# Optimization experiments

Hardware: AMD Instinct MI355X
Metric: run time of the kernel (lower is better)

Reference implementation:

```python
import jax, jax.numpy as jnp
from jax import lax

D_MODEL = 1024
BATCH = 8
SEQ = 2048
DEPTH = 1
DEC_BATCH = 16
DEC_SEQ = 16
PAST_LEN = 2048

CHUNK = 64
EPS = 1e-6
LRU_WIDTH = 512
LRU_BLOCKS = 8
LRU_BLOCK_DIM = LRU_WIDTH // LRU_BLOCKS
CONV_W = 4
LRU_C = 8.0
N_HEADS = 8
N_KV_HEADS = 2
HEAD_DIM = 64
GQ = N_HEADS // N_KV_HEADS
ATTN_WIDTH = N_HEADS * HEAD_DIM
KV_WIDTH = N_KV_HEADS * HEAD_DIM
WINDOW = 128
WINDOW_CHUNKS = WINDOW // CHUNK
MIX_WIDTH = LRU_WIDTH + ATTN_WIDTH
IN_WIDTH = 2 * LRU_WIDTH + ATTN_WIDTH + 2 * KV_WIDTH
PEER_HEADS = 8
N_KEYS = 128
N_EXPERTS = N_KEYS * N_KEYS
PEER_TOPK = 16
D_QUERY = 256
D_HALF = D_QUERY // 2
PEER_BLOCK = 128


def rmsnorm(x, g):
    xf = x.astype(jnp.float32)
    xf = xf * lax.rsqrt(jnp.mean(xf * xf, axis=-1, keepdims=True) + EPS)
    return xf.astype(x.dtype) * g


def project_inputs(xn, w_in, q_g, k_g):
    B, T, _ = xn.shape
    z = xn @ w_in
    o1 = LRU_WIDTH
    o2 = o1 + LRU_WIDTH
    o3 = o2 + ATTN_WIDTH
    o4 = o3 + KV_WIDTH
    u = z[..., :o1]
    gate = z[..., o1:o2]
    q = rmsnorm(z[..., o2:o3].reshape(B, T, N_HEADS, HEAD_DIM), q_g)
    k = rmsnorm(z[..., o3:o4].reshape(B, T, N_KV_HEADS, HEAD_DIM), k_g)
    v = z[..., o4:].reshape(B, T, N_KV_HEADS, HEAD_DIM)
    return u, gate, q, k, v


def causal_conv(u, buf, w, b):
    T = u.shape[1]
    full = jnp.concatenate([buf, u], axis=1)
    out = b + sum(full[:, j:j + T] * w[j] for j in range(CONV_W))
    return out, full[:, -(CONV_W - 1):]


def rg_lru(xc, h0, wa, ba, wi, bi, lam):
    B, T, _ = xc.shape
    xb = xc.reshape(B, T, LRU_BLOCKS, LRU_BLOCK_DIM)
    r = jax.nn.sigmoid(jnp.einsum('btnd,nde->btne', xb, wa).reshape(B, T, LRU_WIDTH) + ba)
    ig = jax.nn.sigmoid(jnp.einsum('btnd,nde->btne', xb, wi).reshape(B, T, LRU_WIDTH) + bi)
    log_a = -LRU_C * r.astype(jnp.float32) * jax.nn.softplus(-lam.astype(jnp.float32))
    a = jnp.exp(log_a)
    drive = jnp.sqrt(-jnp.expm1(2.0 * log_a)) * (ig * xc).astype(jnp.float32)

    def combine(lhs, rhs):
        return (lhs[0] * rhs[0], rhs[0] * lhs[1] + rhs[1])

    a_cum, h = lax.associative_scan(combine, (a, drive), axis=1)
    h = h + a_cum * h0.astype(jnp.float32)[:, None, :]
    return h.astype(xc.dtype), h[:, -1].astype(h0.dtype)


def recurrent_group(u, gate, conv_buf, h0, conv_w, conv_b, wa, ba, wi, bi, lam):
    xc, new_buf = causal_conv(u, conv_buf, conv_w, conv_b)
    h, h_last = rg_lru(xc, h0, wa, ba, wi, bi, lam)
    return h * jax.nn.gelu(gate), new_buf, h_last


def sink_softmax(s, sink_b):
    m = jnp.maximum(jnp.max(s, axis=-1, keepdims=True), sink_b)
    p = jnp.exp(s - m)
    return p / (jnp.sum(p, axis=-1, keepdims=True) + jnp.exp(sink_b - m))


def attention_prompt(q, k, v, sinks):
    B, S = q.shape[:2]
    NC = S // CHUNK
    KB = (WINDOW_CHUNKS + 1) * CHUNK
    qc = q.reshape(B, NC, CHUNK, N_KV_HEADS, GQ, HEAD_DIM)

    def band(t):
        tc = t.reshape(B, NC, CHUNK, N_KV_HEADS, HEAD_DIM)
        tp = jnp.concatenate([jnp.zeros_like(tc[:, :WINDOW_CHUNKS]), tc], axis=1)
        return jnp.concatenate([tp[:, j:j + NC] for j in range(WINDOW_CHUNKS + 1)], axis=2)

    kb, vb = band(k), band(v)
    key_chunk = jnp.arange(NC)[:, None] - WINDOW_CHUNKS + jnp.arange(KB)[None, :] // CHUNK
    valid = (key_chunk >= 0)[None, :, None, None, None, :]
    s = jnp.einsum('bncgrd,bnkgd->bngrck', qc, kb).astype(jnp.float32) * (HEAD_DIM ** -0.5)
    s = jnp.where(valid, s, -jnp.inf)
    sink_b = sinks.astype(jnp.float32).reshape(N_KV_HEADS, GQ)[None, None, :, :, None, None]
    p = sink_softmax(s, sink_b).astype(v.dtype)
    o = jnp.einsum('bngrck,bnkgd->bncgrd', p, vb).reshape(B, S, ATTN_WIDTH)
    return o, k[:, -WINDOW:], v[:, -WINDOW:]


def attention_sample(q, k, v, cache_k, cache_v, sinks):
    B, T = q.shape[:2]
    kf = jnp.concatenate([cache_k, k], axis=1)
    vf = jnp.concatenate([cache_v, v], axis=1)
    qg = q.reshape(B, T, N_KV_HEADS, GQ, HEAD_DIM)
    s = jnp.einsum('btgrd,bkgd->bgrtk', qg, kf).astype(jnp.float32) * (HEAD_DIM ** -0.5)
    sink_b = sinks.astype(jnp.float32).reshape(N_KV_HEADS, GQ)[None, :, :, None, None]
    p = sink_softmax(s, sink_b).astype(v.dtype)
    o = jnp.einsum('bgrtk,bkgd->btgrd', p, vf).reshape(B, T, ATTN_WIDTH)
    return o, kf[:, -WINDOW:], vf[:, -WINDOW:]


def merge_groups(x, lru_out, attn_out, g_lru, g_attn, w_out):
    cat = jnp.concatenate([rmsnorm(lru_out, g_lru), rmsnorm(attn_out, g_attn)], axis=-1)
    return x + cat @ w_out


def peer(xn, w_query, sub_keys1, sub_keys2, expert_u, expert_v):
    T = xn.shape[0]
    q = (xn @ w_query).reshape(T, PEER_HEADS, 2, D_HALF)
    s1 = jnp.einsum('thd,kd->thk', q[:, :, 0], sub_keys1).astype(jnp.float32)
    s2 = jnp.einsum('thd,kd->thk', q[:, :, 1], sub_keys2).astype(jnp.float32)
    v1, i1 = lax.top_k(s1, PEER_TOPK)
    v2, i2 = lax.top_k(s2, PEER_TOPK)
    cand_s = (v1[..., :, None] + v2[..., None, :]).reshape(T, PEER_HEADS, PEER_TOPK * PEER_TOPK)
    cand_i = (i1[..., :, None] * N_KEYS + i2[..., None, :]).reshape(T, PEER_HEADS, PEER_TOPK * PEER_TOPK)
    top_s, top_pos = lax.top_k(cand_s, PEER_TOPK)
    idx = jnp.take_along_axis(cand_i, top_pos, axis=-1)
    gates = jax.nn.softmax(top_s, axis=-1)
    u = expert_u[idx]
    act = jax.nn.gelu(jnp.einsum('thkd,td->thk', u, xn).astype(jnp.float32))
    return jnp.einsum('thk,thkd->td', (gates * act).astype(xn.dtype), expert_v[idx])


def setup_inputs(seed: int = 0) -> dict:
    key = jax.random.key(seed)
    ks = jax.random.split(key, 32)
    f = jnp.float32
    nrm = lambda k, shape, sc: jax.random.normal(k, shape, f) * sc
    cache_win = min(WINDOW, PAST_LEN)
    a8 = jax.random.uniform(ks[12], (DEPTH, LRU_WIDTH), f, minval=0.9, maxval=0.999)
    a_base = a8 ** (1.0 / LRU_C)
    lam = jnp.log(a_base) - jnp.log1p(-a_base)
    return {
        "x_prompt": nrm(ks[0], (BATCH, SEQ, D_MODEL), 1.0),
        "x_sample": nrm(ks[1], (DEC_BATCH, DEC_SEQ, D_MODEL), 1.0),
        "cache_attn_k": nrm(ks[2], (DEPTH, DEC_BATCH, cache_win, N_KV_HEADS, HEAD_DIM), 1.0),
        "cache_attn_v": nrm(ks[3], (DEPTH, DEC_BATCH, cache_win, N_KV_HEADS, HEAD_DIM), 1.0),
        "state_conv": nrm(ks[4], (DEPTH, DEC_BATCH, CONV_W - 1, LRU_WIDTH), 1.0),
        "state_lru": nrm(ks[5], (DEPTH, DEC_BATCH, LRU_WIDTH), 0.5),
        "ln1_g": 1.0 + nrm(ks[6], (DEPTH, D_MODEL), 0.02),
        "w_in": nrm(ks[7], (DEPTH, D_MODEL, IN_WIDTH), D_MODEL ** -0.5),
        "conv_w": nrm(ks[8], (DEPTH, CONV_W, LRU_WIDTH), CONV_W ** -0.5),
        "conv_b": nrm(ks[9], (DEPTH, LRU_WIDTH), 0.01),
        "lru_wa": nrm(ks[10], (DEPTH, LRU_BLOCKS, LRU_BLOCK_DIM, LRU_BLOCK_DIM), LRU_BLOCK_DIM ** -0.5),
        "lru_ba": nrm(ks[11], (DEPTH, LRU_WIDTH), 0.01),
        "lru_wi": nrm(ks[13], (DEPTH, LRU_BLOCKS, LRU_BLOCK_DIM, LRU_BLOCK_DIM), LRU_BLOCK_DIM ** -0.5),
        "lru_bi": nrm(ks[14], (DEPTH, LRU_WIDTH), 0.01),
        "lru_lambda": lam,
        "q_norm_g": 1.0 + nrm(ks[15], (DEPTH, HEAD_DIM), 0.02),
        "k_norm_g": 1.0 + nrm(ks[16], (DEPTH, HEAD_DIM), 0.02),
        "attn_sinks": nrm(ks[17], (DEPTH, N_HEADS), 0.5),
        "g_lru_out": 1.0 + nrm(ks[18], (DEPTH, LRU_WIDTH), 0.02),
        "g_attn_out": 1.0 + nrm(ks[19], (DEPTH, ATTN_WIDTH), 0.02),
        "w_out": nrm(ks[20], (DEPTH, MIX_WIDTH, D_MODEL), MIX_WIDTH ** -0.5),
        "ln2_g": 1.0 + nrm(ks[21], (DEPTH, D_MODEL), 0.02),
        "peer_w_query": nrm(ks[22], (DEPTH, D_MODEL, PEER_HEADS * D_QUERY), D_MODEL ** -0.5),
        "peer_sub_keys1": nrm(ks[23], (DEPTH, N_KEYS, D_HALF), D_HALF ** -0.5),
        "peer_sub_keys2": nrm(ks[24], (DEPTH, N_KEYS, D_HALF), D_HALF ** -0.5),
        "peer_u": nrm(ks[25], (DEPTH, N_EXPERTS, D_MODEL), D_MODEL ** -0.5),
        "peer_v": nrm(ks[26], (DEPTH, N_EXPERTS, D_MODEL), 0.1),
    }


def reference(x_prompt, x_sample, cache_attn_k, cache_attn_v, state_conv, state_lru,
              ln1_g, w_in, conv_w, conv_b, lru_wa, lru_ba, lru_wi, lru_bi, lru_lambda,
              q_norm_g, k_norm_g, attn_sinks, g_lru_out, g_attn_out, w_out, ln2_g,
              peer_w_query, peer_sub_keys1, peer_sub_keys2, peer_u, peer_v):
    y_p, y_s = x_prompt, x_sample
    Bp, Sp = y_p.shape[:2]
    Bs, Ts = y_s.shape[:2]
    nk_p, nv_p, nc_p, nh_p = [], [], [], []
    nk_s, nv_s, nc_s, nh_s = [], [], [], []
    for l in range(DEPTH):
        lru_args = (conv_w[l], conv_b[l], lru_wa[l], lru_ba[l], lru_wi[l], lru_bi[l], lru_lambda[l])
        peer_args = (peer_w_query[l], peer_sub_keys1[l], peer_sub_keys2[l], peer_u[l], peer_v[l])

        u, gate, q, k, v = project_inputs(rmsnorm(y_p, ln1_g[l]), w_in[l], q_norm_g[l], k_norm_g[l])
        zero_buf = jnp.zeros((Bp, CONV_W - 1, LRU_WIDTH), y_p.dtype)
        zero_h = jnp.zeros((Bp, LRU_WIDTH), y_p.dtype)
        lru_out, cbuf, h_last = recurrent_group(u, gate, zero_buf, zero_h, *lru_args)
        attn_out, kbuf, vbuf = attention_prompt(q, k, v, attn_sinks[l])
        y_p = merge_groups(y_p, lru_out, attn_out, g_lru_out[l], g_attn_out[l], w_out[l])
        xn2 = rmsnorm(y_p, ln2_g[l]).reshape(-1, PEER_BLOCK, D_MODEL)
        ffn = lax.map(lambda blk: peer(blk, *peer_args), xn2)
        y_p = y_p + ffn.reshape(Bp, Sp, D_MODEL)
        nk_p.append(kbuf); nv_p.append(vbuf); nc_p.append(cbuf); nh_p.append(h_last)

        u, gate, q, k, v = project_inputs(rmsnorm(y_s, ln1_g[l]), w_in[l], q_norm_g[l], k_norm_g[l])
        lru_out, cbuf, h_last = recurrent_group(u, gate, state_conv[l], state_lru[l], *lru_args)
        attn_out, kbuf, vbuf = attention_sample(q, k, v, cache_attn_k[l], cache_attn_v[l], attn_sinks[l])
        y_s = merge_groups(y_s, lru_out, attn_out, g_lru_out[l], g_attn_out[l], w_out[l])
        xn2 = rmsnorm(y_s, ln2_g[l]).reshape(Bs * Ts, D_MODEL)
        y_s = y_s + peer(xn2, *peer_args).reshape(Bs, Ts, D_MODEL)
        nk_s.append(kbuf); nv_s.append(vbuf); nc_s.append(cbuf); nh_s.append(h_last)

    return (y_p, y_s,
            jnp.stack(nk_p), jnp.stack(nv_p), jnp.stack(nc_p), jnp.stack(nh_p),
            jnp.stack(nk_s), jnp.stack(nv_s), jnp.stack(nc_s), jnp.stack(nh_s))
```

## Files before the change

kernel.hip:

```cpp
#include <hip/hip_runtime.h>
#include <hip/hip_cooperative_groups.h>
#include <cstdio>
namespace cg = cooperative_groups;

#define DI __device__ __forceinline__
typedef __bf16 bf2_t __attribute__((ext_vector_type(2)));
typedef float fl2_t __attribute__((ext_vector_type(2)));
typedef short bf16x8 __attribute__((ext_vector_type(8)));
typedef float f32x16 __attribute__((ext_vector_type(16)));
typedef unsigned short u16;
typedef unsigned u32x4 __attribute__((ext_vector_type(4)));
#define MFMA32(a, b, c) __builtin_amdgcn_mfma_f32_32x32x16_bf16((a), (b), (c), 0, 0, 0)

constexpr int TP = 16384, TS = 256, TT = 16640;
constexpr float EPS = 1e-6f;
constexpr float USCALE = 512.0f, VSCALE = 64.0f;

constexpr size_t O_Y = 0;
constexpr size_t O_KP = 17039360, O_VP = 17170432, O_CONVP = 17301504, O_LRUP = 17313792;
constexpr size_t O_KS = 17317888, O_VS = 17580032, O_CONVS = 17842176, O_LRUS = 17866752;

constexpr size_t al(size_t x) { return (x + 255) & ~size_t(255); }
constexpr size_t W_WTIN = 0;
constexpr size_t W_WTOUT = W_WTIN + al(1792ull * 1024 * 2);
constexpr size_t W_WTQ = W_WTOUT + al(1024ull * 1024 * 2);
constexpr size_t W_K1B = W_WTQ + al(2048ull * 1024 * 2);
constexpr size_t W_K2B = W_K1B + al(128 * 128 * 2);
constexpr size_t W_WAT = W_K2B + al(128 * 128 * 2);
constexpr size_t W_WIT = W_WAT + al(8 * 64 * 64 * 2);
constexpr size_t W_C8 = W_WIT + al(8 * 64 * 64 * 2);
constexpr size_t W_UB = W_C8 + al(512 * 4);
constexpr size_t W_VB = W_UB + al(16384ull * 1024 * 2);
constexpr size_t W_RB = W_VB + al(16384ull * 1024 * 2);
constexpr size_t W_XB = W_RB;
constexpr size_t W_CAT = W_RB;
constexpr size_t W_SIDX = W_RB;
constexpr size_t W_SGATE = W_RB + al(TT * 128ull * 4);
constexpr size_t W_RC = W_RB + al(TT * 1024ull * 2);
constexpr size_t W_U = W_RC;
constexpr size_t W_GG = W_RC + TT * 512ull * 2;
constexpr size_t W_HB = W_RC;
constexpr size_t W_Q = W_RC + al(TT * 1024ull * 2);
constexpr size_t W_KP = W_Q + al(TT * 512ull * 2);
constexpr size_t W_KS = W_KP + al(TP * 128ull * 2);
constexpr size_t W_VTP = W_KS + al(16 * 192 * 128 * 2);
constexpr size_t W_VTS = W_VTP + al(8 * 128 * 2048ull * 2);
constexpr size_t W_SUMA = W_VTS + al(16 * 128 * 192 * 2);
constexpr size_t W_SUMH = W_SUMA + al(512 * 512 * 4);
constexpr size_t W_RS1 = W_SUMH + al(512 * 512 * 4);
constexpr size_t W_SSQL = W_RS1 + al(TT * 4);
constexpr size_t W_SSQA = W_SSQL + al(TT * 4 * 4);
constexpr size_t W_SSQ2 = W_SSQA + al(TT * 8 * 4);
constexpr size_t W_PQ = W_SSQ2 + al(TT * 16 * 4);
constexpr size_t W_PART = W_PQ;
constexpr size_t W_WTS = W_SGATE + al(TT * 128ull * 4);
constexpr size_t W_RS2 = W_PQ + al(TT * 2048ull * 2);
constexpr size_t W_BAR = W_RS2 + al(TT * 4);
constexpr size_t W_END = W_BAR + al(3456 * 4);

struct Params {
  const float *x_p, *x_s, *cache_k, *cache_v, *state_conv, *state_lru, *ln1_g, *w_in, *conv_w, *conv_b,
      *lru_wa, *lru_ba, *lru_wi, *lru_bi, *lru_lambda, *q_g, *k_g, *sinks, *g_lru, *g_attn, *w_out, *ln2_g,
      *w_query, *sk1, *sk2, *peer_u, *peer_v;
  float* out;
  char* ws;
};

DI unsigned pk2(float a, float b) {
  fl2_t f = {a, b};
  return __builtin_bit_cast(unsigned, __builtin_convertvector(f, bf2_t));
}
DI float bf_lo(unsigned u) { return __uint_as_float(u << 16); }
DI float bf_hi(unsigned u) { return __uint_as_float(u & 0xffff0000u); }
DI float bf1(u16 v) { return __uint_as_float(((unsigned)v) << 16); }
DI float sigmoidf_(float x) { return 1.0f / (1.0f + __expf(-x)); }
DI float gelu_(float x) {
  float z = 0.7978845608028654f * (x + 0.044715f * x * x * x);
  return x / (1.0f + __expf(-2.0f * z));
}
DI int crow(int r, int h) { return (r & 3) + 8 * (r >> 2) + 4 * h; }

DI void transpose_tile(const float* __restrict__ src, int ld_src, u16* __restrict__ dst, int ld_dst, int k0, int n0,
                       const float* __restrict__ gain, float* tile) {
  const int tid = threadIdx.x;
  const int c = tid & 63, r0 = tid >> 6;
  __syncthreads();
#pragma unroll 4
  for (int rr = 0; rr < 16; ++rr) {
    int r = rr * 4 + r0;
    float v = src[(size_t)(k0 + r) * ld_src + n0 + c];
    if (gain) v *= gain[k0 + r];
    tile[r * 65 + c] = v;
  }
  __syncthreads();
  const int n = tid >> 2, kq = (tid & 3) * 16;
  unsigned pk[8];
#pragma unroll
  for (int i = 0; i < 8; ++i) pk[i] = pk2(tile[(kq + 2 * i) * 65 + n], tile[(kq + 2 * i + 1) * 65 + n]);
  uint4* d = (uint4*)(dst + (size_t)(n0 + n) * ld_dst + k0 + kq);
  d[0] = make_uint4(pk[0], pk[1], pk[2], pk[3]);
  d[1] = make_uint4(pk[4], pk[5], pk[6], pk[7]);
}

DI void phase0(const Params& p, char* smem) {
  const int nb = gridDim.x, bid = blockIdx.x, tid = threadIdx.x;
  char* ws = p.ws;
  float* tile = (float*)smem;
  for (int it = bid; it < 1232; it += nb) {
    if (it < 448) {
      int kt = it / 28, nt = it % 28;
      transpose_tile(p.w_in, 1792, (u16*)(ws + W_WTIN), 1024, kt * 64, nt * 64, p.ln1_g, tile);
    } else if (it < 704) {
      int j = it - 448;
      int kt = j >> 4, nt = j & 15;
      const float* gain = (kt < 8) ? p.g_lru : (p.g_attn - 512);
      transpose_tile(p.w_out, 1024, (u16*)(ws + W_WTOUT), 1024, kt * 64, nt * 64, gain, tile);
    } else if (it < 1216) {
      int j = it - 704;
      int kt = j >> 5, nt = j & 31;
      transpose_tile(p.w_query, 2048, (u16*)(ws + W_WTQ), 1024, kt * 64, nt * 64, p.ln2_g, tile);
    } else {
      int j = it - 1216;
      int n = j & 7;
      if (j < 8) transpose_tile(p.lru_wa + n * 4096, 64, (u16*)(ws + W_WAT) + n * 4096, 64, 0, 0, nullptr, tile);
      else transpose_tile(p.lru_wi + n * 4096, 64, (u16*)(ws + W_WIT) + n * 4096, 64, 0, 0, nullptr, tile);
    }
  }
  const size_t gt = (size_t)bid * 256 + tid, gstride = (size_t)nb * 256;
  {
    for (size_t i = gt; i < 16384ull * 64; i += gstride) {
      const int e = (int)(i >> 6), c16 = (int)(i & 63);
      const float4* su = (const float4*)(p.peer_u + (size_t)e * 1024 + c16 * 16);
      const float4* sv = (const float4*)(p.peer_v + (size_t)e * 1024 + c16 * 16);
      const float4* g2 = (const float4*)(p.ln2_g + c16 * 16);
      u32x4 ou, ov;
#pragma unroll
      for (int q = 0; q < 4; ++q) {
        const float4 a = su[q], g = g2[q], c = sv[q];
        int pu = 0, pv = 0;
        pu = __builtin_amdgcn_cvt_pk_fp8_f32(a.x * g.x * USCALE, a.y * g.y * USCALE, pu, false);
        pu = __builtin_amdgcn_cvt_pk_fp8_f32(a.z * g.z * USCALE, a.w * g.w * USCALE, pu, true);
        pv = __builtin_amdgcn_cvt_pk_fp8_f32(c.x * VSCALE, c.y * VSCALE, pv, false);
        pv = __builtin_amdgcn_cvt_pk_fp8_f32(c.z * VSCALE, c.w * VSCALE, pv, true);
        ou[q] = (unsigned)pu; ov[q] = (unsigned)pv;
      }
      const size_t off = ((size_t)((c16 >> 3) * 16384 + e)) * 128 + (c16 & 7) * 16;
      *(u32x4*)(ws + W_UB + off) = ou;
      *(u32x4*)(ws + W_VB + off) = ov;
    }
  }
  for (size_t i = gt; i < 4096; i += gstride) {
    const float* s = (i < 2048) ? p.sk1 : p.sk2;
    size_t j = (i & 2047);
    const float4* sp = (const float4*)s + j * 2;
    float4 a = sp[0], b = sp[1];
// ... 21 lines not shown
      dv[0] = va; dv[1] = vb;
    }
    u16* vt = (u16*)(ws + W_VTS) + (size_t)b * 128 * 192;
    float vv[8] = {va.x, va.y, va.z, va.w, vb.x, vb.y, vb.z, vb.w};
#pragma unroll
    for (int q = 0; q < 8; ++q) vt[(size_t)(c8i * 8 + q) * 192 + t] = (u16)(pk2(vv[q], 0.f) & 0xffffu);
  }
  for (size_t i = gt; i < 16 * 48 * 128; i += gstride) {
    int b = (int)(i / (48 * 128)), rem = (int)(i % (48 * 128));
    ((u16*)(ws + W_KS))[(size_t)(b * 192 + 144) * 128 + rem] = 0;
    int ch = rem / 48, tt = rem % 48;
    ((u16*)(ws + W_VTS))[(size_t)(b * 128 + ch) * 192 + 144 + tt] = 0;
  }
  {
    const int lane = tid & 63;
    const int gw = bid * 4 + (tid >> 6), nw = nb * 4;
    for (int m = gw; m < TT; m += nw) {
      const float* xr = (m < TP) ? (p.x_p + (size_t)m * 1024) : (p.x_s + (size_t)(m - TP) * 1024);
      const float4* xp = (const float4*)xr;
      float ss = 0.f;
      uint4* dst = (uint4*)(ws + W_XB + (size_t)m * 2048);
#pragma unroll
      for (int q = 0; q < 2; ++q) {
        float4 a = xp[q * 128 + lane * 2], b = xp[q * 128 + lane * 2 + 1];
        ss += a.x * a.x + a.y * a.y + a.z * a.z + a.w * a.w + b.x * b.x + b.y * b.y + b.z * b.z + b.w * b.w;
        dst[q * 64 + lane] = make_uint4(pk2(a.x, a.y), pk2(a.z, a.w), pk2(b.x, b.y), pk2(b.z, b.w));
      }
#pragma unroll
      for (int s = 32; s >= 1; s >>= 1) ss += __shfl_xor(ss, s);
      if (lane == 0) ((float*)(ws + W_RS1))[m] = rsqrtf(ss * (1.0f / 1024.0f) + EPS);
    }
  }
}

template <int MODE>
DI void gemm_tile(const Params& p, int mt, int nt, char* smem) {
  constexpr int LROW = 144;
  char* ws = p.ws;
  const char* Wt = ws + (MODE == 1 ? W_WTIN : (MODE == 2 ? W_WTOUT : W_WTQ));
  const char* X = ws + (MODE == 1 ? W_XB : (MODE == 2 ? W_CAT : W_HB));
  char* sW = smem;
  char* sX = smem + 128 * LROW;
  const int tid = threadIdx.x, lane = tid & 63, w = tid >> 6, wn = w & 1, wm = w >> 1;
  const int tl = lane & 31, h = lane >> 5;
  const char* gW = Wt + (size_t)(nt * 128) * 2048;
  const char* gX = X + (size_t)(mt * 128) * 2048;
  u32x4 rW[4], rX[4];
  f32x16 acc[2][2];
#pragma unroll
  for (int i = 0; i < 2; ++i)
#pragma unroll
    for (int j = 0; j < 2; ++j)
#pragma unroll
      for (int r = 0; r < 16; ++r) acc[i][j][r] = 0.f;

  const int m_lane[2] = {mt * 128 + wm * 64 + tl, mt * 128 + wm * 64 + 32 + tl};
  float ratio[2] = {1.f, 1.f}, fscale[2] = {1.f, 1.f};
  if (MODE == 2) {
#pragma unroll
    for (int j = 0; j < 2; ++j) {
      const float4 sl = *(const float4*)(ws + W_SSQL + (size_t)m_lane[j] * 16);
      const float4 sa0 = *(const float4*)(ws + W_SSQA + (size_t)m_lane[j] * 32);
      const float4 sa1 = *(const float4*)(ws + W_SSQA + (size_t)m_lane[j] * 32 + 16);
      float rsl = rsqrtf((sl.x + sl.y + sl.z + sl.w) * (1.0f / 512.0f) + EPS);
      float rsa = rsqrtf((sa0.x + sa0.y + sa0.z + sa0.w + sa1.x + sa1.y + sa1.z + sa1.w) * (1.0f / 512.0f) + EPS);
      ratio[j] = rsl / rsa;
// ... 173 lines not shown
            unsigned p01 = pk2(v0, v1), p23 = pk2(v2, v3);
            vt[(size_t)(ch + 0) * vstride] = (u16)(p01 & 0xffffu);
            vt[(size_t)(ch + 1) * vstride] = (u16)(p01 >> 16);
            vt[(size_t)(ch + 2) * vstride] = (u16)(p23 & 0xffffu);
            vt[(size_t)(ch + 3) * vstride] = (u16)(p23 >> 16);
            if (fdst) *(float4*)(fdst + ch) = make_float4(v0, v1, v2, v3);
          }
      }
    }
  } else if (MODE == 2) {
#pragma unroll
    for (int j = 0; j < 2; ++j) {
      const int m = m_lane[j];
      const float* xr = (m < TP) ? (p.x_p + (size_t)m * 1024) : (p.x_s + (size_t)(m - TP) * 1024);
      float* yr = p.out + O_Y + (size_t)m * 1024;
      u16* hb = (u16*)(ws + W_HB) + (size_t)m * 1024;
      float ss = 0.f;
#pragma unroll
      for (int i = 0; i < 2; ++i)
#pragma unroll
        for (int g = 0; g < 4; ++g) {
          int n = ncol0 + i * 32 + 8 * g + 4 * h;
          const float4 xv = *(const float4*)(xr + n);
          float v0 = xv.x + acc[i][j][4 * g] * fscale[j], v1 = xv.y + acc[i][j][4 * g + 1] * fscale[j],
                v2 = xv.z + acc[i][j][4 * g + 2] * fscale[j], v3 = xv.w + acc[i][j][4 * g + 3] * fscale[j];
          *(float4*)(yr + n) = make_float4(v0, v1, v2, v3);
          *(uint2*)(hb + n) = make_uint2(pk2(v0, v1), pk2(v2, v3));
          ss += v0 * v0 + v1 * v1 + v2 * v2 + v3 * v3;
        }
      ss += __shfl_xor(ss, 32);
      if (h == 0) ((float*)(ws + W_SSQ2))[(size_t)m * 16 + nt * 2 + wn] = ss;
    }
  } else {
#pragma unroll
    for (int j = 0; j < 2; ++j) {
      if (nt == 0 && wn == 0 && h == 0) ((float*)(ws + W_RS2))[m_lane[j]] = fscale[j];
      u16* pq = (u16*)(ws + W_PQ) + (size_t)m_lane[j] * 2048;
#pragma unroll
      for (int i = 0; i < 2; ++i)
#pragma unroll
        for (int g = 0; g < 4; ++g) {
          int n = ncol0 + i * 32 + 8 * g + 4 * h;
          float v0 = acc[i][j][4 * g] * fscale[j], v1 = acc[i][j][4 * g + 1] * fscale[j],
                v2 = acc[i][j][4 * g + 2] * fscale[j], v3 = acc[i][j][4 * g + 3] * fscale[j];
          *(uint2*)(pq + n) = make_uint2(pk2(v0, v1), pk2(v2, v3));
        }
    }
  }
}

#define SCAN_STEP(CTRL) { \
    const float Ap = __uint_as_float(__builtin_amdgcn_update_dpp(0x3f800000u, __float_as_uint(A), CTRL, 0xF, 0xF, false)); \
    const float Hp = __uint_as_float(__builtin_amdgcn_update_dpp(0u, __float_as_uint(H), CTRL, 0xF, 0xF, false)); \
    H = A * Hp + H; A = A * Ap; }
template <int FINAL>
DI void lru_item(const Params& p, int item, char* smem) {
  char* ws = p.ws;
  const bool samp = item >= 512;
  int b, c, m0, nvalid;
  if (!samp) { b = item >> 6; c = item & 63; m0 = b * 2048 + c * 32; nvalid = 32; }
  else { b = item - 512; c = 0; m0 = TP + b * 16; nvalid = 16; }
  const int tid = threadIdx.x, lane = tid & 63, w = tid >> 6, tl = lane & 31, h = lane >> 5;
  u16* XC = (u16*)smem;
  float* hin = (float*)(smem + 32 * 1040);
  __syncthreads();
  {
    const int ch = 2 * tid;
    const float2 w0 = *(const float2*)(p.conv_w + ch), w1 = *(const float2*)(p.conv_w + 512 + ch),
                 w2 = *(const float2*)(p.conv_w + 1024 + ch), w3 = *(const float2*)(p.conv_w + 1536 + ch),
                 cb = *(const float2*)(p.conv_b + ch);
    float2 r0 = {0.f, 0.f}, r1 = {0.f, 0.f}, r2 = {0.f, 0.f};
    const u16* ub = (const u16*)(ws + W_U);
    if (!samp) {
      if (c > 0) {
        unsigned a0 = *(const unsigned*)(ub + (size_t)(m0 - 3) * 512 + ch), a1 = *(const unsigned*)(ub + (size_t)(m0 - 2) * 512 + ch),
                 a2 = *(const unsigned*)(ub + (size_t)(m0 - 1) * 512 + ch);
        r0 = {bf_lo(a0), bf_hi(a0)}; r1 = {bf_lo(a1), bf_hi(a1)}; r2 = {bf_lo(a2), bf_hi(a2)};
      }
    } else {
// ... 238 lines not shown
          pp[1] = pk2(S[kt][8 * s2 + 2], S[kt][8 * s2 + 3]);
          pp[2] = pk2(S[kt][8 * s2 + 4], S[kt][8 * s2 + 5]);
          pp[3] = pk2(S[kt][8 * s2 + 6], S[kt][8 * s2 + 7]);
          const bf16x8 bp = __builtin_bit_cast(bf16x8, pp);
#pragma unroll
          for (int dt = 0; dt < 2; ++dt) {
            const int d = dt * 32 + tl;
            const uint2 lo = *(const uint2*)(sV + d * 400 + (kc * 64 + kt * 32 + 16 * s2 + 4 * h) * 2);
            const uint2 hi = *(const uint2*)(sV + d * 400 + (kc * 64 + kt * 32 + 16 * s2 + 8 + 4 * h) * 2);
            u32x4 av4;
            av4[0] = lo.x; av4[1] = lo.y; av4[2] = hi.x; av4[3] = hi.y;
            O[dt] = MFMA32(__builtin_bit_cast(bf16x8, av4), bp, O[dt]);
          }
        }
    }
    const float inv = 1.0f / lrun;
    float ss = 0.f;
    u16* dst = (u16*)(ws + W_CAT) + (size_t)mqj * 1024 + 512 + hq * 64;
#pragma unroll
    for (int dt = 0; dt < 2; ++dt)
#pragma unroll
      for (int g4 = 0; g4 < 4; ++g4) {
        int d = dt * 32 + 8 * g4 + 4 * h;
        float v0 = O[dt][4 * g4] * inv, v1 = O[dt][4 * g4 + 1] * inv, v2 = O[dt][4 * g4 + 2] * inv, v3 = O[dt][4 * g4 + 3] * inv;
        ss += v0 * v0 + v1 * v1 + v2 * v2 + v3 * v3;
        if (qvalid) *(uint2*)(dst + d) = make_uint2(pk2(v0, v1), pk2(v2, v3));
      }
    ss += __shfl_xor(ss, 32);
    if (qvalid && h == 0) ((float*)(ws + W_SSQA))[(size_t)mqj * 8 + hq] = ss;
    }
  }
}

DI unsigned f2ord(float f) { unsigned u = __float_as_uint(f); return u ^ ((unsigned)((int)u >> 31) | 0x80000000u); }
DI float ord2f(unsigned u) { return __uint_as_float((u & 0x80000000u) ? (u ^ 0x80000000u) : ~u); }
DI void cas_desc(unsigned& a, unsigned& b) { unsigned mx = a > b ? a : b, mn = a > b ? b : a; a = mx; b = mn; }
DI void sort16_desc(unsigned (&v)[16]) {
#pragma unroll
  for (int k = 2; k <= 16; k <<= 1)
#pragma unroll
    for (int j = k >> 1; j > 0; j >>= 1)
#pragma unroll
      for (int i = 0; i < 16; ++i) {
        int l = i ^ j;
        if (l > i) {
          if ((i & k) == 0) cas_desc(v[i], v[l]); else cas_desc(v[l], v[i]);
        }
      }
}
DI void merge16_desc(unsigned (&v)[16]) {
#pragma unroll
  for (int j = 8; j > 0; j >>= 1)
#pragma unroll
    for (int i = 0; i < 16; ++i) {
      int l = i ^ j;
      if (l > i) cas_desc(v[i], v[l]);
    }
}
DI void merge_top16(unsigned (&a)[16], unsigned (&b)[16]) {
#pragma unroll
  for (int i = 0; i < 16; ++i) a[i] = a[i] > b[15 - i] ? a[i] : b[15 - i];
  merge16_desc(a);
}

struct CandTab { int i[64]; int j[64]; int n; };
constexpr CandTab make_tab() {
  CandTab t{};
  int n = 0;
  for (int i = 0; i < 16; ++i)
    for (int j = 0; j < 16; ++j)
      if ((i + 1) * (j + 1) <= 16) { t.i[n] = i; t.j[n] = j; ++n; }
  t.n = n;
  return t;
}

DI void route_item(const Params& p, int item, char* smem) {
  char* ws = p.ws;
  const int tid = threadIdx.x, lane = tid & 63, w = tid >> 6, tl = lane & 31, h = lane >> 5;
  const int tt = item >> 3, hd = item & 7;
  const int m0 = tt * 64;
  const int half = w >> 1, tq = w & 1;
  const int m = m0 + tq * 32 + tl;
  unsigned* L = (unsigned*)smem;
  __syncthreads();
  {
    const u16* Kb = (const u16*)(ws + (half ? W_K2B : W_K1B));
    const u16* pq = (const u16*)(ws + W_PQ) + (size_t)m * 2048 + hd * 256 + half * 128;
    f32x16 acc[4];
#pragma unroll
    for (int kt = 0; kt < 4; ++kt)
#pragma unroll
      for (int r = 0; r < 16; ++r) acc[kt][r] = 0.f;
#pragma unroll 2
    for (int kk = 0; kk < 8; ++kk) {
      const bf16x8 bqv = *(const bf16x8*)(pq + kk * 16 + h * 8);
#pragma unroll
      for (int kt = 0; kt < 4; ++kt) {
        const bf16x8 ak = *(const bf16x8*)(Kb + (size_t)(kt * 32 + tl) * 128 + kk * 16 + h * 8);
        acc[kt] = MFMA32(ak, bqv, acc[kt]);
      }
    }
    unsigned top[16], tmp[16];
#pragma unroll
    for (int r = 0; r < 16; ++r) top[r] = (f2ord(acc[0][r]) & ~127u) | (unsigned)(127 - (0 * 32 + crow(r, h)));
    sort16_desc(top);
#pragma unroll
    for (int kt = 1; kt < 4; ++kt) {
#pragma unroll
      for (int r = 0; r < 16; ++r) tmp[r] = (f2ord(acc[kt][r]) & ~127u) | (unsigned)(127 - (kt * 32 + crow(r, h)));
      sort16_desc(tmp);
      merge_top16(top, tmp);
    }
#pragma unroll
    for (int i = 0; i < 16; ++i) tmp[i] = __shfl_xor(top[i], 32);
    merge_top16(top, tmp);
    if (h == 0) {
      uint4* dst = (uint4*)(L + (half * 64 + tq * 32 + tl) * 16);
      dst[0] = make_uint4(top[0], top[1], top[2], top[3]);
      dst[1] = make_uint4(top[4], top[5], top[6], top[7]);
      dst[2] = make_uint4(top[8], top[9], top[10], top[11]);
      dst[3] = make_uint4(top[12], top[13], top[14], top[15]);
    }
  }
  __syncthreads();
  if (tid < 64) {
    constexpr CandTab CT = make_tab();
    const int tok = tid;
    unsigned l1[16], l2[16];
    {
      const uint4* s1 = (const uint4*)(L + tok * 16);
      const uint4* s2 = (const uint4*)(L + (64 + tok) * 16);
#pragma unroll
      for (int q = 0; q < 4; ++q) {
        uint4 a = s1[q], b = s2[q];
        l1[4 * q] = a.x; l1[4 * q + 1] = a.y; l1[4 * q + 2] = a.z; l1[4 * q + 3] = a.w;
        l2[4 * q] = b.x; l2[4 * q + 1] = b.y; l2[4 * q + 2] = b.z; l2[4 * q + 3] = b.w;
      }
    }
    float f1[16], f2[16];
#pragma unroll
    for (int i = 0; i < 16; ++i) { f1[i] = ord2f(l1[i] & ~127u); f2[i] = ord2f(l2[i] & ~127u); }
    unsigned top[16], tmp[16];
#pragma unroll
    for (int grp = 0; grp < 4; ++grp) {
#pragma unroll
      for (int q = 0; q < 16; ++q) {
        const int cidx = grp * 16 + q;
        unsigned key = 0;
        if (cidx < CT.n) {
          const int ci = CT.i[cidx], cj = CT.j[cidx];
          key = (f2ord(f1[ci] + f2[cj]) & ~255u) | (unsigned)(255 - (ci * 16 + cj));
        }
        if (grp == 0) top[q] = key; else tmp[q] = key;
      }
      if (grp == 0) sort16_desc(top);
      else { sort16_desc(tmp); merge_top16(top, tmp); }
    }
    float sv[16]; int ex[16];
    float smax = -INFINITY;
#pragma unroll
    for (int q = 0; q < 16; ++q) {
      const int code = 255 - (int)(top[q] & 255u);
      const int ci = code >> 4, cj = code & 15;
      const unsigned a = L[tok * 16 + ci], bb = L[(64 + tok) * 16 + cj];
      const int i1 = 127 - (int)(a & 127u), i2 = 127 - (int)(bb & 127u);
      sv[q] = ord2f(a & ~127u) + ord2f(bb & ~127u);
      ex[q] = i1 * 128 + i2;
      smax = fmaxf(smax, sv[q]);
    }
    float sum = 0.f;
#pragma unroll
    for (int q = 0; q < 16; ++q) { sv[q] = __expf(sv[q] - smax); sum += sv[q]; }
    const float inv = 1.0f / sum;
    const int mm = m0 + tok;
    int4* di = (int4*)((int*)(ws + W_SIDX) + (size_t)mm * 128 + hd * 16);
    float4* dg = (float4*)((float*)(ws + W_SGATE) + (size_t)mm * 128 + hd * 16);
#pragma unroll
    for (int q = 0; q < 4; ++q) {
      di[q] = make_int4(ex[4 * q], ex[4 * q + 1], ex[4 * q + 2], ex[4 * q + 3]);
      dg[q] = make_float4(sv[4 * q] * inv, sv[4 * q + 1] * inv, sv[4 * q + 2] * inv, sv[4 * q + 3] * inv);
    }
  }
}

DI void peer_u_phase(const Params& p) {
  char* ws = p.ws;
  const int lane = threadIdx.x & 63, w = threadIdx.x >> 6, g = lane >> 3, li = lane & 7;
  const int v = blockIdx.x & 7, bx = blockIdx.x >> 3, nbx = (gridDim.x - v + 7) >> 3;
  const int gwx = bx * 4 + w, nwx = nbx * 4;
  const char* Us = ws + W_UB + (size_t)v * 16384 * 128 + li * 16;
  const int* sidx = (const int*)(ws + W_SIDX) + g * 16;
  int4 ix[4];
  u32x4 hq0, hq1;
  int m = gwx;
  if (m < TT) {
#pragma unroll
    for (int q = 0; q < 4; ++q) ix[q] = ((const int4*)(sidx + (size_t)m * 128))[q];
    const u32x4* hp = (const u32x4*)(ws + W_HB + (size_t)m * 2048 + v * 256 + li * 32);
    hq0 = hp[0]; hq1 = hp[1];
  }
  for (; m < TT; m += nwx) {
    const int idx[16] = {ix[0].x, ix[0].y, ix[0].z, ix[0].w, ix[1].x, ix[1].y, ix[1].z, ix[1].w,
                         ix[2].x, ix[2].y, ix[2].z, ix[2].w, ix[3].x, ix[3].y, ix[3].z, ix[3].w};
    u32x4 rows[16];
#pragma unroll
    for (int s2 = 0; s2 < 16; ++s2) rows[s2] = *(const u32x4*)(Us + (size_t)idx[s2] * 128);
    fl2_t hv[8];
// ... 172 lines not shown
    } else {
      XB_SPIN(xb_ld(&bar[XB_XGEN(b.x)]) == gen, bar);
      __builtin_amdgcn_fence(__ATOMIC_ACQUIRE, "agent");
      asm volatile("s_waitcnt vmcnt(0)" ::: "memory");
    }
  }
  __syncthreads();
}

__global__ void __launch_bounds__(256, 2) hymba_mega(Params p) {
  __shared__ __attribute__((aligned(16))) char smem[53248];
  __shared__ uint4 xb_words;
  cg::grid_group grid = cg::this_grid();
  const int nb = gridDim.x, bid = blockIdx.x;
  if (threadIdx.x == 0) xb_words = make_uint4(0u, 0u, 0u, 0u);
  __syncthreads();
  XcdBarrier xb = xcd_barrier_post((unsigned*)(p.ws + W_BAR), (volatile LAS unsigned*)&xb_words);
  if (p.out == nullptr) grid.sync();
  phase0(p, smem);
  xcd_barrier(xb);
  for (int t = bid; t < 130 * 14; t += nb) gemm_tile<1>(p, t / 14, t % 14, smem);
  xcd_barrier(xb);
  for (int it = bid; it < 512; it += nb) lru_item<0>(p, it, smem);
  xcd_barrier(xb);
  for (int it = bid; it < 528 + 544; it += nb) {
    if (it < 528) lru_item<1>(p, it, smem);
    else attn_item(p, it - 528, smem);
  }
  xcd_barrier(xb);
  for (int t = bid; t < 130 * 8; t += nb) gemm_tile<2>(p, t >> 3, t & 7, smem);
  xcd_barrier(xb);
  for (int t = bid; t < 130 * 16; t += nb) gemm_tile<3>(p, t >> 4, t & 15, smem);
  xcd_barrier(xb);
  for (int it = bid; it < 260 * 8; it += nb) route_item(p, it, smem);
  xcd_barrier(xb);
  peer_u_phase(p);
  xcd_barrier(xb);
  peer_combine(p);
  xcd_barrier(xb);
  peer_v_phase(p);
}

extern "C" void kernel_launch(void* const* d_in, const int* in_sizes, int n_in, void* d_out, int out_size, void* d_ws,
                              size_t ws_size, hipStream_t stream) {
  static int grid_blocks = 0;
  if (!grid_blocks) {
    int dev = 0, cus = 0, per_cu = 0;
    (void)hipGetDevice(&dev);
    (void)hipDeviceGetAttribute(&cus, hipDeviceAttributeMultiprocessorCount, dev);
    (void)hipOccupancyMaxActiveBlocksPerMultiprocessor(&per_cu, hymba_mega, 256, 0);
    if (per_cu > 2) per_cu = 2;
    if (per_cu < 1) per_cu = 1;
    grid_blocks = cus * per_cu;
  }
  if (ws_size < W_END) fprintf(stderr, "workspace too small: %zu < %zu\n", ws_size, (size_t)W_END);
  Params p{};
  const float** pp = (const float**)&p;
  for (int i = 0; i < 27; ++i) pp[i] = (const float*)d_in[i];
  p.out = (float*)d_out;
  p.ws = (char*)d_ws;
  (void)hipMemsetAsync((char*)d_ws + W_BAR, 0, XCD_BAR_WORDS * 4, stream);
  void* args[] = {&p};
  hipError_t e = hipLaunchCooperativeKernel((void*)hymba_mega, dim3(grid_blocks), dim3(256), args, 0, stream);
  if (e != hipSuccess) fprintf(stderr, "cooperative launch failed: %s (grid %d)\n", hipGetErrorString(e), grid_blocks);
}
```

Measured before the change: 999.2 us.

## Fold product-key scoring into query projection weights and fuse top-k into GEMM epilogue

Precomputes W_query·sub_keysᵀ (with the ln2 gain) in phase 0, so the MODE 3 GEMM produces key scores directly instead of query vectors. Per-half top-16 selection then runs in the GEMM epilogue and writes compact top lists. The separate routing GEMM pass and the large bf16 query buffer write and read go away. Routing becomes a lightweight per-(token,head) product-top-k pass, at the cost of scores computed from bf16-rounded folded weights, which changes numerics slightly.

```diff
diff --git a/kernel.hip b/kernel.hip
--- a/kernel.hip
+++ b/kernel.hip
@@ -52,6 +52,7 @@
 constexpr size_t W_SSQA = W_SSQL + al(TT * 4 * 4);
 constexpr size_t W_SSQ2 = W_SSQA + al(TT * 8 * 4);
 constexpr size_t W_PQ = W_SSQ2 + al(TT * 16 * 4);
+constexpr size_t W_TOPL = W_PQ;
 constexpr size_t W_PART = W_PQ;
 constexpr size_t W_WTS = W_SGATE + al(TT * 128ull * 4);
 constexpr size_t W_RS2 = W_PQ + al(TT * 2048ull * 2);
@@ -102,11 +103,60 @@
   d[1] = make_uint4(pk[4], pk[5], pk[6], pk[7]);
 }
 
+DI void wf_tile(const Params& p, int hh, int ktile) {
+  const int tid = threadIdx.x, lane = tid & 63, w = tid >> 6, wn = w & 1, wm = w >> 1, tl = lane & 31, h = lane >> 5;
+  const float* sk = (hh & 1) ? p.sk2 : p.sk1;
+  f32x16 acc[2][2];
+#pragma unroll
+  for (int i = 0; i < 2; ++i)
+#pragma unroll
+    for (int j = 0; j < 2; ++j)
+#pragma unroll
+      for (int r = 0; r < 16; ++r) acc[i][j][r] = 0.f;
+  const int kcol0 = ktile * 128 + wm * 64 + tl;
+  const float g2a = p.ln2_g[kcol0], g2b = p.ln2_g[kcol0 + 32];
+#pragma unroll 2
+  for (int kk = 0; kk < 8; ++kk) {
+    bf16x8 a[2], b[2];
+#pragma unroll
+    for (int i = 0; i < 2; ++i) {
+      const float4* sp = (const float4*)(sk + (size_t)(wn * 64 + i * 32 + tl) * 128 + kk * 16 + h * 8);
+      const float4 x = sp[0], y = sp[1];
+      u32x4 t; t[0] = pk2(x.x, x.y); t[1] = pk2(x.z, x.w); t[2] = pk2(y.x, y.y); t[3] = pk2(y.z, y.w);
+      a[i] = __builtin_bit_cast(bf16x8, t);
+    }
+#pragma unroll
+    for (int j = 0; j < 2; ++j) {
+      const float gg = j ? g2b : g2a;
+      const float4* sp = (const float4*)(p.w_query + (size_t)(kcol0 + j * 32) * 2048 + hh * 128 + kk * 16 + h * 8);
+      const float4 x = sp[0], y = sp[1];
+      u32x4 t; t[0] = pk2(x.x * gg, x.y * gg); t[1] = pk2(x.z * gg, x.w * gg); t[2] = pk2(y.x * gg, y.y * gg); t[3] = pk2(y.z * gg, y.w * gg);
+      b[j] = __builtin_bit_cast(bf16x8, t);
+    }
+#pragma unroll
+    for (int i = 0; i < 2; ++i)
+#pragma unroll
+      for (int j = 0; j < 2; ++j) acc[i][j] = MFMA32(a[i], b[j], acc[i][j]);
+  }
+  u16* dst = (u16*)(p.ws + W_WTQ);
+#pragma unroll
+  for (int i = 0; i < 2; ++i)
+#pragma unroll
+    for (int j = 0; j < 2; ++j)
+#pragma unroll
+      for (int r = 0; r < 16; r += 2) {
+        const int key = wn * 64 + i * 32 + crow(r, h);
+        const unsigned pkv = pk2(acc[i][j][r], acc[i][j][r + 1]);
+        dst[(size_t)(hh * 128 + key) * 1024 + kcol0 + j * 32] = (u16)(pkv & 0xffffu);
+        dst[(size_t)(hh * 128 + key + 1) * 1024 + kcol0 + j * 32] = (u16)(pkv >> 16);
+      }
+}
+
 DI void phase0(const Params& p, char* smem) {
   const int nb = gridDim.x, bid = blockIdx.x, tid = threadIdx.x;
   char* ws = p.ws;
   float* tile = (float*)smem;
-  for (int it = bid; it < 1232; it += nb) {
+  for (int it = bid; it < 848; it += nb) {
     if (it < 448) {
       int kt = it / 28, nt = it % 28;
       transpose_tile(p.w_in, 1792, (u16*)(ws + W_WTIN), 1024, kt * 64, nt * 64, p.ln1_g, tile);
@@ -115,12 +165,10 @@
       int kt = j >> 4, nt = j & 15;
       const float* gain = (kt < 8) ? p.g_lru : (p.g_attn - 512);
       transpose_tile(p.w_out, 1024, (u16*)(ws + W_WTOUT), 1024, kt * 64, nt * 64, gain, tile);
-    } else if (it < 1216) {
-      int j = it - 704;
-      int kt = j >> 5, nt = j & 31;
-      transpose_tile(p.w_query, 2048, (u16*)(ws + W_WTQ), 1024, kt * 64, nt * 64, p.ln2_g, tile);
+    } else if (it < 832) {
+      wf_tile(p, (it - 704) >> 3, (it - 704) & 7);
     } else {
-      int j = it - 1216;
+      int j = it - 832;
       int n = j & 7;
       if (j < 8) transpose_tile(p.lru_wa + n * 4096, 64, (u16*)(ws + W_WAT) + n * 4096, 64, 0, 0, nullptr, tile);
       else transpose_tile(p.lru_wi + n * 4096, 64, (u16*)(ws + W_WIT) + n * 4096, 64, 0, 0, nullptr, tile);
@@ -208,6 +256,38 @@
     }
   }
 }
+
+DI unsigned f2ord(float f) { unsigned u = __float_as_uint(f); return u ^ ((unsigned)((int)u >> 31) | 0x80000000u); }
+DI float ord2f(unsigned u) { return __uint_as_float((u & 0x80000000u) ? (u ^ 0x80000000u) : ~u); }
+DI void cas_desc(unsigned& a, unsigned& b) { unsigned mx = a > b ? a : b, mn = a > b ? b : a; a = mx; b = mn; }
+DI void sort16_desc(unsigned (&v)[16]) {
+#pragma unroll
+  for (int k = 2; k <= 16; k <<= 1)
+#pragma unroll
+    for (int j = k >> 1; j > 0; j >>= 1)
+#pragma unroll
+      for (int i = 0; i < 16; ++i) {
+        int l = i ^ j;
+        if (l > i) {
+          if ((i & k) == 0) cas_desc(v[i], v[l]); else cas_desc(v[l], v[i]);
+        }
+      }
+}
+DI void merge16_desc(unsigned (&v)[16]) {
+#pragma unroll
+  for (int j = 8; j > 0; j >>= 1)
+#pragma unroll
+    for (int i = 0; i < 16; ++i) {
+      int l = i ^ j;
+      if (l > i) cas_desc(v[i], v[l]);
+    }
+}
+DI void merge_top16(unsigned (&a)[16], unsigned (&b)[16]) {
+#pragma unroll
+  for (int i = 0; i < 16; ++i) a[i] = a[i] > b[15 - i] ? a[i] : b[15 - i];
+  merge16_desc(a);
+}
+
 
 template <int MODE>
 DI void gemm_tile(const Params& p, int mt, int nt, char* smem) {
@@ -447,19 +527,45 @@
       if (h == 0) ((float*)(ws + W_SSQ2))[(size_t)m * 16 + nt * 2 + wn] = ss;
     }
   } else {
+    unsigned* Lx = (unsigned*)smem;
+    unsigned topj[2][16];
 #pragma unroll
     for (int j = 0; j < 2; ++j) {
       if (nt == 0 && wn == 0 && h == 0) ((float*)(ws + W_RS2))[m_lane[j]] = fscale[j];
-      u16* pq = (u16*)(ws + W_PQ) + (size_t)m_lane[j] * 2048;
-#pragma unroll
-      for (int i = 0; i < 2; ++i)
-#pragma unroll
-        for (int g = 0; g < 4; ++g) {
-          int n = ncol0 + i * 32 + 8 * g + 4 * h;
-          float v0 = acc[i][j][4 * g] * fscale[j], v1 = acc[i][j][4 * g + 1] * fscale[j],
-                v2 = acc[i][j][4 * g + 2] * fscale[j], v3 = acc[i][j][4 * g + 3] * fscale[j];
-          *(uint2*)(pq + n) = make_uint2(pk2(v0, v1), pk2(v2, v3));
-        }
+      unsigned tmp[16];
+#pragma unroll
+      for (int r = 0; r < 16; ++r) topj[j][r] = (f2ord(acc[0][j][r] * fscale[j]) & ~127u) | (unsigned)(127 - (wn * 64 + crow(r, h)));
+      sort16_desc(topj[j]);
+#pragma unroll
+      for (int r = 0; r < 16; ++r) tmp[r] = (f2ord(acc[1][j][r] * fscale[j]) & ~127u) | (unsigned)(127 - (wn * 64 + 32 + crow(r, h)));
+      sort16_desc(tmp);
+      merge_top16(topj[j], tmp);
+#pragma unroll
+      for (int i = 0; i < 16; ++i) tmp[i] = __shfl_xor(topj[j][i], 32);
+      merge_top16(topj[j], tmp);
+    }
+    __syncthreads();
+    if (wn == 1 && h == 0) {
+#pragma unroll
+      for (int j = 0; j < 2; ++j) {
+        u32x4* d4 = (u32x4*)(Lx + ((wm * 2 + j) * 32 + tl) * 16);
+#pragma unroll
+        for (int q = 0; q < 4; ++q) { u32x4 v4; v4[0] = topj[j][4 * q]; v4[1] = topj[j][4 * q + 1]; v4[2] = topj[j][4 * q + 2]; v4[3] = topj[j][4 * q + 3]; d4[q] = v4; }
+      }
+    }
+    __syncthreads();
+    if (wn == 0 && h == 0) {
+#pragma unroll
+      for (int j = 0; j < 2; ++j) {
+        unsigned tmp[16];
+        const u32x4* s4 = (const u32x4*)(Lx + ((wm * 2 + j) * 32 + tl) * 16);
+#pragma unroll
+        for (int q = 0; q < 4; ++q) { const u32x4 v4 = s4[q]; tmp[4 * q] = v4[0]; tmp[4 * q + 1] = v4[1]; tmp[4 * q + 2] = v4[2]; tmp[4 * q + 3] = v4[3]; }
+        merge_top16(topj[j], tmp);
+        u32x4* g4 = (u32x4*)((unsigned*)(ws + W_TOPL) + ((size_t)m_lane[j] * 16 + nt) * 16);
+#pragma unroll
+        for (int q = 0; q < 4; ++q) { u32x4 v4; v4[0] = topj[j][4 * q]; v4[1] = topj[j][4 * q + 1]; v4[2] = topj[j][4 * q + 2]; v4[3] = topj[j][4 * q + 3]; g4[q] = v4; }
+      }
     }
   }
 }
@@ -764,37 +870,6 @@
   }
 }
 
-DI unsigned f2ord(float f) { unsigned u = __float_as_uint(f); return u ^ ((unsigned)((int)u >> 31) | 0x80000000u); }
-DI float ord2f(unsigned u) { return __uint_as_float((u & 0x80000000u) ? (u ^ 0x80000000u) : ~u); }
-DI void cas_desc(unsigned& a, unsigned& b) { unsigned mx = a > b ? a : b, mn = a > b ? b : a; a = mx; b = mn; }
-DI void sort16_desc(unsigned (&v)[16]) {
-#pragma unroll
-  for (int k = 2; k <= 16; k <<= 1)
-#pragma unroll
-    for (int j = k >> 1; j > 0; j >>= 1)
-#pragma unroll
-      for (int i = 0; i < 16; ++i) {
-        int l = i ^ j;
-        if (l > i) {
-          if ((i & k) == 0) cas_desc(v[i], v[l]); else cas_desc(v[l], v[i]);
-        }
-      }
-}
-DI void merge16_desc(unsigned (&v)[16]) {
-#pragma unroll
-  for (int j = 8; j > 0; j >>= 1)
-#pragma unroll
-    for (int i = 0; i < 16; ++i) {
-      int l = i ^ j;
-      if (l > i) cas_desc(v[i], v[l]);
-    }
-}
-DI void merge_top16(unsigned (&a)[16], unsigned (&b)[16]) {
-#pragma unroll
-  for (int i = 0; i < 16; ++i) a[i] = a[i] > b[15 - i] ? a[i] : b[15 - i];
-  merge16_desc(a);
-}
-
 struct CandTab { int i[64]; int j[64]; int n; };
 constexpr CandTab make_tab() {
   CandTab t{};
@@ -806,69 +881,26 @@
   return t;
 }
 
-DI void route_item(const Params& p, int item, char* smem) {
+DI void route2(const Params& p, char* smem) {
   char* ws = p.ws;
-  const int tid = threadIdx.x, lane = tid & 63, w = tid >> 6, tl = lane & 31, h = lane >> 5;
-  const int tt = item >> 3, hd = item & 7;
-  const int m0 = tt * 64;
-  const int half = w >> 1, tq = w & 1;
-  const int m = m0 + tq * 32 + tl;
-  unsigned* L = (unsigned*)smem;
-  __syncthreads();
-  {
-    const u16* Kb = (const u16*)(ws + (half ? W_K2B : W_K1B));
-    const u16* pq = (const u16*)(ws + W_PQ) + (size_t)m * 2048 + hd * 256 + half * 128;
-    f32x16 acc[4];
-#pragma unroll
-    for (int kt = 0; kt < 4; ++kt)
-#pragma unroll
-      for (int r = 0; r < 16; ++r) acc[kt][r] = 0.f;
-#pragma unroll 2
-    for (int kk = 0; kk < 8; ++kk) {
-      const bf16x8 bqv = *(const bf16x8*)(pq + kk * 16 + h * 8);
-#pragma unroll
-      for (int kt = 0; kt < 4; ++kt) {
-        const bf16x8 ak = *(const bf16x8*)(Kb + (size_t)(kt * 32 + tl) * 128 + kk * 16 + h * 8);
-        acc[kt] = MFMA32(ak, bqv, acc[kt]);
-      }
-    }
-    unsigned top[16], tmp[16];
-#pragma unroll
-    for (int r = 0; r < 16; ++r) top[r] = (f2ord(acc[0][r]) & ~127u) | (unsigned)(127 - (0 * 32 + crow(r, h)));
-    sort16_desc(top);
-#pragma unroll
-    for (int kt = 1; kt < 4; ++kt) {
-#pragma unroll
-      for (int r = 0; r < 16; ++r) tmp[r] = (f2ord(acc[kt][r]) & ~127u) | (unsigned)(127 - (kt * 32 + crow(r, h)));
-      sort16_desc(tmp);
-      merge_top16(top, tmp);
-    }
-#pragma unroll
-    for (int i = 0; i < 16; ++i) tmp[i] = __shfl_xor(top[i], 32);
-    merge_top16(top, tmp);
-    if (h == 0) {
-      uint4* dst = (uint4*)(L + (half * 64 + tq * 32 + tl) * 16);
-      dst[0] = make_uint4(top[0], top[1], top[2], top[3]);
-      dst[1] = make_uint4(top[4], top[5], top[6], top[7]);
-      dst[2] = make_uint4(top[8], top[9], top[10], top[11]);
-      dst[3] = make_uint4(top[12], top[13], top[14], top[15]);
-    }
-  }
-  __syncthreads();
-  if (tid < 64) {
-    constexpr CandTab CT = make_tab();
-    const int tok = tid;
+  constexpr CandTab CT = make_tab();
+  const int tid = threadIdx.x;
+  unsigned* Lp = (unsigned*)smem + tid * 33;
+  for (int base = blockIdx.x * 256; base < TT * 8; base += gridDim.x * 256) {
+    const int it = base + tid;
+    const int mm = it >> 3, hd = it & 7;
     unsigned l1[16], l2[16];
     {
-      const uint4* s1 = (const uint4*)(L + tok * 16);
-      const uint4* s2 = (const uint4*)(L + (64 + tok) * 16);
+      const u32x4* s1 = (const u32x4*)((const unsigned*)(ws + W_TOPL) + ((size_t)mm * 16 + hd * 2) * 16);
 #pragma unroll
       for (int q = 0; q < 4; ++q) {
-        uint4 a = s1[q], b = s2[q];
-        l1[4 * q] = a.x; l1[4 * q + 1] = a.y; l1[4 * q + 2] = a.z; l1[4 * q + 3] = a.w;
-        l2[4 * q] = b.x; l2[4 * q + 1] = b.y; l2[4 * q + 2] = b.z; l2[4 * q + 3] = b.w;
-      }
-    }
+        const u32x4 a = s1[q], b = s1[4 + q];
+        l1[4 * q] = a[0]; l1[4 * q + 1] = a[1]; l1[4 * q + 2] = a[2]; l1[4 * q + 3] = a[3];
+        l2[4 * q] = b[0]; l2[4 * q + 1] = b[1]; l2[4 * q + 2] = b[2]; l2[4 * q + 3] = b[3];
+      }
+    }
+#pragma unroll
+    for (int i = 0; i < 16; ++i) { Lp[i] = l1[i]; Lp[16 + i] = l2[i]; }
     float f1[16], f2[16];
 #pragma unroll
     for (int i = 0; i < 16; ++i) { f1[i] = ord2f(l1[i] & ~127u); f2[i] = ord2f(l2[i] & ~127u); }
@@ -894,7 +926,7 @@
     for (int q = 0; q < 16; ++q) {
       const int code = 255 - (int)(top[q] & 255u);
       const int ci = code >> 4, cj = code & 15;
-      const unsigned a = L[tok * 16 + ci], bb = L[(64 + tok) * 16 + cj];
+      const unsigned a = Lp[ci], bb = Lp[16 + cj];
       const int i1 = 127 - (int)(a & 127u), i2 = 127 - (int)(bb & 127u);
       sv[q] = ord2f(a & ~127u) + ord2f(bb & ~127u);
       ex[q] = i1 * 128 + i2;
@@ -904,7 +936,6 @@
 #pragma unroll
     for (int q = 0; q < 16; ++q) { sv[q] = __expf(sv[q] - smax); sum += sv[q]; }
     const float inv = 1.0f / sum;
-    const int mm = m0 + tok;
     int4* di = (int4*)((int*)(ws + W_SIDX) + (size_t)mm * 128 + hd * 16);
     float4* dg = (float4*)((float*)(ws + W_SGATE) + (size_t)mm * 128 + hd * 16);
 #pragma unroll
@@ -1143,7 +1174,8 @@
   xcd_barrier(xb);
   for (int t = bid; t < 130 * 16; t += nb) gemm_tile<3>(p, t >> 4, t & 15, smem);
   xcd_barrier(xb);
-  for (int it = bid; it < 260 * 8; it += nb) route_item(p, it, smem);
+  __syncthreads();
+  route2(p, smem);
   xcd_barrier(xb);
   peer_u_phase(p);
   xcd_barrier(xb);
```

New measurement: 937.5 us. -6.2%, faster.
